# Kernel optimization log

Hardware: AMD Instinct MI355X
Metric: run time of the kernel (lower is better)

Reference implementation:

```python
"""Two layers of a hybrid decoder trunk with three parallel, gate-merged token mixers.

Each layer: x -> RMSNorm -> ONE combined input projection whose columns are split into
  A) multi-scale retention (RetNet, chunkwise-recurrent form, rotary xPos-style rotation),
  B) DeepSeek-Sparse-Attention style top-k sparse attention chosen by a light indexer,
  C) chunked gMLP spatial gating (causal 128x128 position mixing per channel group),
  a SiLU gate path per branch (Mamba-style widening) and three per-channel merge gates.
Each branch is projected to D_MODEL, the three are merged by sigmoid gates, then one
output projection is added to the residual stream.

Inputs:  x (BATCH, SEQ, D_MODEL) float32, positions (BATCH, SEQ) int32, layer-stacked weights.
Output:  (BATCH, SEQ, D_MODEL) float32.
"""
import jax, jax.numpy as jnp
from jax import lax
import numpy as np

D_MODEL = 4096
BATCH = 2
SEQ = 8192
DEPTH = 2

BRANCH_W = D_MODEL // 2
N_BRANCH = 3
RET_HEAD_DIM = 256
RET_W = BRANCH_W
RET_HEADS = RET_W // RET_HEAD_DIM
RET_CHUNK = 128
DSA_HEAD_DIM = 128
DSA_W = BRANCH_W
DSA_HEADS = DSA_W // DSA_HEAD_DIM
DSA_KV_HEADS = 4
DSA_KV_W = DSA_KV_HEADS * DSA_HEAD_DIM
IDX_HEADS = 32
IDX_DIM = 128
TOPK_MAX = 256
Q_BLOCK = 128
GM_W = BRANCH_W
GM_GROUPS = 16
GM_GROUP_DIM = GM_W // GM_GROUPS
GM_CHUNK = 128

ROPE_THETA = 10000.0
EPS = 1e-6

IN_SPLITS = (RET_W, RET_W, RET_W, RET_W,
             DSA_W, DSA_KV_W, DSA_KV_W,
             IDX_HEADS * IDX_DIM, IDX_DIM, IDX_HEADS,
             DSA_W,
             GM_W, GM_W, GM_W,
             N_BRANCH * D_MODEL)
N_IN = sum(IN_SPLITS)


def rms_norm(x, g):
    xf = x.astype(jnp.float32)
    y = xf * lax.rsqrt(jnp.mean(xf * xf, axis=-1, keepdims=True) + EPS)
    return (y * g.astype(jnp.float32)).astype(x.dtype)


def layer_norm(x, g):
    xf = x.astype(jnp.float32)
    mu = jnp.mean(xf, axis=-1, keepdims=True)
    xc = xf - mu
    y = xc * lax.rsqrt(jnp.mean(xc * xc, axis=-1, keepdims=True) + EPS)
    return (y * g.astype(jnp.float32)).astype(x.dtype)


def rope(x, pos):
    d = x.shape[-1]
    half = d // 2
    inv = 1.0 / (ROPE_THETA ** (jnp.arange(half, dtype=jnp.float32) * 2.0 / d))
    ang = pos.astype(jnp.float32)[..., None] * inv
    cos = jnp.cos(ang)[:, :, None, :]
    sin = jnp.sin(ang)[:, :, None, :]
    x1 = x[..., :half].astype(jnp.float32)
    x2 = x[..., half:].astype(jnp.float32)
    return jnp.concatenate([x1 * cos - x2 * sin, x2 * cos + x1 * sin], axis=-1).astype(x.dtype)


def retention(q, k, v, pos):
    """Multi-scale retention, chunkwise-recurrent form. q,k (B,S,H,dk), v (B,S,H,dv)."""
    B, S, H, dk = q.shape
    dv = v.shape[-1]
    C = RET_CHUNK
    N = S // C
    q = rope(q, pos).astype(jnp.float32)
    k = rope(k, pos).astype(jnp.float32) * (dk ** -0.5)
    v = v.astype(jnp.float32)
    log_g = jnp.log(1.0 - jnp.power(2.0, -5.0 - jnp.arange(H, dtype=jnp.float32)))
    n = jnp.arange(C, dtype=jnp.float32)
    diff = n[:, None] - n[None, :]
    decay = jnp.where(diff >= 0, jnp.exp(log_g[:, None, None] * jnp.maximum(diff, 0.0)), 0.0)
    xi = jnp.exp(log_g[:, None] * (n + 1.0))
    zeta = jnp.exp(log_g[:, None] * (C - 1.0 - n))
    chunk_decay = jnp.exp(log_g * C)

    def to_chunks(a):
        return a.reshape(B, N, C, H, a.shape[-1]).transpose(1, 0, 3, 2, 4)

    def step(R, qkv):
        qc, kc, vc = qkv
        inner = jnp.einsum('bhnm,bhme->bhne', jnp.einsum('bhnd,bhmd->bhnm', qc, kc) * decay, vc)
        cross = jnp.einsum('bhnd,bhde->bhne', qc * xi[..., None], R)
        R = R * chunk_decay[:, None, None] + jnp.einsum('bhmd,bhme->bhde', kc * zeta[..., None], vc)
        return R, inner + cross

    R0 = jnp.zeros((B, H, dk, dv), jnp.float32)
    _, out = lax.scan(step, R0, (to_chunks(q), to_chunks(k), to_chunks(v)))
    return out.transpose(1, 0, 3, 2, 4).reshape(B, S, H, dv)


def dsa_attention(q, k, v, q_idx, k_idx, w_idx, topk):
    """Indexer-selected sparse attention.
    q (B,S,H,dh), k/v (B,S,KVH,dh), q_idx (B,S,HI,DI), k_idx (B,S,DI), w_idx (B,S,HI)."""
    B, S, H, dh = q.shape
    KVH = k.shape[2]
    G = H // KVH
    nb = S // Q_BLOCK
    key_pos = jnp.arange(S)

    def block(args):
        qb, qib, wb, t0 = args
        t_pos = t0 + jnp.arange(Q_BLOCK)
        s = jnp.einsum('bthd,bsd->bths', qib, k_idx).astype(jnp.float32) * (IDX_DIM ** -0.5)
        w = wb.astype(jnp.float32) * (IDX_HEADS ** -0.5)
        score = jnp.einsum('bth,bths->bts', w, jax.nn.relu(s))
        causal = key_pos[None, :] <= t_pos[:, None]
        score = jnp.where(causal[None], score, -jnp.inf)
        _, sel = lax.top_k(score, topk)
        k_sel = jax.vmap(lambda kb, ib: kb[ib])(k, sel)
        v_sel = jax.vmap(lambda vb, ib: vb[ib])(v, sel)
        valid = sel <= t_pos[None, :, None]
        qg = qb.reshape(B, Q_BLOCK, KVH, G, dh)
        logits = jnp.einsum('btkgd,btskd->btkgs', qg, k_sel).astype(jnp.float32) * (dh ** -0.5)
        logits = jnp.where(valid[:, :, None, None, :], logits, -jnp.inf)
        p = jax.nn.softmax(logits, axis=-1)
        o = jnp.einsum('btkgs,btskd->btkgd', p.astype(v.dtype), v_sel)
        return o.reshape(B, Q_BLOCK, H, dh)

    def to_blocks(a):
        a = a.reshape((B, nb, Q_BLOCK) + a.shape[2:])
        return jnp.moveaxis(a, 1, 0)

    t0s = jnp.arange(nb, dtype=jnp.int32) * Q_BLOCK
    out = lax.map(block, (to_blocks(q), to_blocks(q_idx), to_blocks(w_idx), t0s))
    return jnp.moveaxis(out, 0, 1).reshape(B, S, H, dh)


def spatial_gating(u, v, g_norm, w_s, b_s):
    """Chunked causal gMLP spatial gating. u,v (B,S,GM_W); w_s (G,C,C); b_s (G,C)."""
    B, S, _ = u.shape
    C = GM_CHUNK
    N = S // C
    v = layer_norm(v, g_norm)
    vc = v.reshape(B, N, C, GM_GROUPS, GM_GROUP_DIM)
    uc = u.reshape(B, N, C, GM_GROUPS, GM_GROUP_DIM)
    w_masked = w_s * jnp.tril(jnp.ones((C, C), w_s.dtype))[None]
    mixed = jnp.einsum('gts,bnsgc->bntgc', w_masked, vc) + b_s.T[None, None, :, :, None]
    return (uc * mixed).reshape(B, S, GM_W)


def setup_inputs(seed: int = 0) -> dict:
    key = jax.random.key(seed)
    ks = jax.random.split(key, 12)
    x = jax.random.normal(ks[0], (BATCH, SEQ, D_MODEL), jnp.float32)
    offset = jax.random.randint(ks[1], (BATCH, 1), 0, 1024, dtype=jnp.int32)
    positions = (offset + jnp.arange(SEQ, dtype=jnp.int32)[None, :]).astype(jnp.int32)
    norm_gain = 1.0 + 0.02 * jax.random.normal(ks[2], (DEPTH, D_MODEL), jnp.float32)
    w_in = jax.random.normal(ks[3], (DEPTH, D_MODEL, N_IN), jnp.float32) * (D_MODEL ** -0.5)
    ret_norm_gain = 1.0 + 0.02 * jax.random.normal(ks[4], (DEPTH, RET_W), jnp.float32)
    q_norm_gain = 1.0 + 0.02 * jax.random.normal(ks[5], (DEPTH, DSA_HEAD_DIM), jnp.float32)
    k_norm_gain = 1.0 + 0.02 * jax.random.normal(ks[6], (DEPTH, DSA_HEAD_DIM), jnp.float32)
    gm_norm_gain = 1.0 + 0.02 * jax.random.normal(ks[7], (DEPTH, GM_W), jnp.float32)
    w_spatial = jax.random.normal(ks[8], (DEPTH, GM_GROUPS, GM_CHUNK, GM_CHUNK), jnp.float32) * (GM_CHUNK ** -0.5)
    b_spatial = 1.0 + 0.02 * jax.random.normal(ks[9], (DEPTH, GM_GROUPS, GM_CHUNK), jnp.float32)
    w_branch = jax.random.normal(ks[10], (DEPTH, N_BRANCH, BRANCH_W, D_MODEL), jnp.float32) * (BRANCH_W ** -0.5)
    w_out = jax.random.normal(ks[11], (DEPTH, D_MODEL, D_MODEL), jnp.float32) * (D_MODEL ** -0.5)
    return {"x": x, "positions": positions, "norm_gain": norm_gain, "w_in": w_in,
            "ret_norm_gain": ret_norm_gain, "q_norm_gain": q_norm_gain, "k_norm_gain": k_norm_gain,
            "gm_norm_gain": gm_norm_gain, "w_spatial": w_spatial, "b_spatial": b_spatial,
            "w_branch": w_branch, "w_out": w_out}


def reference(x, positions, norm_gain, w_in, ret_norm_gain, q_norm_gain, k_norm_gain,
              gm_norm_gain, w_spatial, b_spatial, w_branch, w_out):
    B, S, _ = x.shape
    topk = min(TOPK_MAX, S // 4)
    split_points = np.cumsum(IN_SPLITS)[:-1].tolist()
    for l in range(DEPTH):
        xn = rms_norm(x, norm_gain[l])
        h = jnp.einsum('bsd,dn->bsn', xn, w_in[l])
        (rq, rk, rv, rg, dq, dk, dv, iq, ik, iw, dg, gu, gv, gg, mg) = jnp.split(h, split_points, axis=-1)

        ret = retention(rq.reshape(B, S, RET_HEADS, RET_HEAD_DIM),
                        rk.reshape(B, S, RET_HEADS, RET_HEAD_DIM),
                        rv.reshape(B, S, RET_HEADS, RET_HEAD_DIM), positions)
        ret = layer_norm(ret, ret_norm_gain[l].reshape(RET_HEADS, RET_HEAD_DIM)).astype(x.dtype)
        y_ret = jax.nn.silu(rg) * ret.reshape(B, S, RET_W)

        q = rope(rms_norm(dq.reshape(B, S, DSA_HEADS, DSA_HEAD_DIM), q_norm_gain[l]), positions)
        k = rope(rms_norm(dk.reshape(B, S, DSA_KV_HEADS, DSA_HEAD_DIM), k_norm_gain[l]), positions)
        v = dv.reshape(B, S, DSA_KV_HEADS, DSA_HEAD_DIM)
        qi = rope(iq.reshape(B, S, IDX_HEADS, IDX_DIM), positions)
        ki = rope(ik[:, :, None, :], positions)[:, :, 0]
        att = dsa_attention(q, k, v, qi, ki, iw, topk)
        y_dsa = jax.nn.silu(dg) * att.reshape(B, S, DSA_W)

        sg = spatial_gating(jax.nn.gelu(gu), jax.nn.gelu(gv), gm_norm_gain[l], w_spatial[l], b_spatial[l])
        y_gm = jax.nn.silu(gg) * sg

        gates = jax.nn.sigmoid(mg).reshape(B, S, N_BRANCH, D_MODEL)
        merged = (gates[:, :, 0] * jnp.einsum('bsw,wd->bsd', y_ret, w_branch[l, 0])
                  + gates[:, :, 1] * jnp.einsum('bsw,wd->bsd', y_dsa, w_branch[l, 1])
                  + gates[:, :, 2] * jnp.einsum('bsw,wd->bsd', y_gm, w_branch[l, 2]))
        x = x + jnp.einsum('bsd,de->bse', merged, w_out[l])
    return x
```

## Files before the change

### kernel.hip

```cpp
#include <hip/hip_runtime.h>
#include <cstdio>
#include <cstdint>
#ifndef PG8_WGM
#define PG8_WGM 8
#endif
namespace pg8 {
#define PG8_LAS __attribute__((address_space(3)))
typedef unsigned short bf16_t;
typedef short bf16x8 __attribute__((ext_vector_type(8)));
typedef float f32x4 __attribute__((ext_vector_type(4)));
typedef unsigned u32x4 __attribute__((ext_vector_type(4)));
constexpr int BM = 256, BK = 64, HALF = 128, HTB = HALF * BK * 2  , STAGE_BYTES = 8 * HTB, NXCD = 8, WGM = PG8_WGM;

__host__ __device__ __forceinline__ int lds_byte(int r, int c) { const int st = (r >> 4) * 2 + (c >> 5), rr = r & 15, cc = c & 31, ob = rr * 64 + cc * 2; return st * 1024 + (ob ^ (((ob >> 9) & 1) << 5)); }
__host__ __device__ __forceinline__ void stage_rc(int b, int& R, int& C) { const int st = b / 1024, sb = b % 1024, swz = sb ^ (((sb >> 9) & 1) << 5); R = (st >> 1) * 16 + swz / 64; C = (st & 1) * 32 + (swz % 64) / 2; }
__host__ __device__ __forceinline__ int perm32(int rho) { const int n = rho >> 4, i = rho & 15; return 8 * (i >> 2) + 4 * n + (i & 3); }

struct Unit { int pm, pn; };
struct Gemm { const bf16_t* A; const bf16_t* Bt; int M, N, K; int ld = 0; };

struct StaticOrder {
    int nM, nN, nwg, G, c, limit;
    __host__ __device__ void init(int M, int N, int G_, int c_) { nM = M / BM; nN = N / BM; nwg = nM * nN; G = G_; c = c_; limit = nwg; }
    __host__ __device__ void unit_of(int L, Unit& u) const {
        int wgid = L; { const int q = nwg / NXCD, r = nwg % NXCD, xcd = wgid % NXCD, off = wgid / NXCD; wgid = (xcd < r ? xcd * (q + 1) : r * (q + 1) + (xcd - r) * q) + off; }
        const int nig = WGM * nN, gid = wgid / nig, fm = gid * WGM, gsz = (nM - fm) < WGM ? (nM - fm) : WGM;
        u.pm = fm + ((wgid % nig) % gsz); u.pn = (wgid % nig) / gsz; }
    __host__ __device__ bool next(int i, Unit& u) const {
        const long L = (long)i * G + c; if (L >= limit) return false;
        int wgid = (int)L; { const int q = nwg / NXCD, r = nwg % NXCD, xcd = wgid % NXCD, off = wgid / NXCD; wgid = (xcd < r ? xcd * (q + 1) : r * (q + 1) + (xcd - r) * q) + off; }
        const int nig = WGM * nN, gid = wgid / nig, fm = gid * WGM, gsz = (nM - fm) < WGM ? (nM - fm) : WGM;
        u.pm = fm + ((wgid % nig) % gsz); u.pn = (wgid % nig) / gsz; return true;
    }
    __device__ __forceinline__ void a_ready(const Unit&) const {}
    __device__ __forceinline__ void done(const Unit&) const {}
};

struct SplitOrder {
    StaticOrder base; int first, c;
    __device__ __forceinline__ bool next(int i, Unit& u) const { if (i > 0) return false; base.unit_of(first + (c >> 2), u); return true; }
    __device__ __forceinline__ void a_ready(const Unit&) const {}
    __device__ __forceinline__ void done(const Unit&) const {}
};
struct StaticOrderN {
    int nM, nN, nwg, G, c;
    __host__ __device__ void init(int M, int N, int G_, int c_) { nM = M / BM; nN = N / BM; nwg = nM * nN; G = G_; c = c_; }
    __host__ __device__ bool next(int i, Unit& u) const {
        const long L = (long)i * G + c; if (L >= nwg) return false;
        int wgid = (int)L; { const int q = nwg / NXCD, r = nwg % NXCD, xcd = wgid % NXCD, off = wgid / NXCD; wgid = (xcd < r ? xcd * (q + 1) : r * (q + 1) + (xcd - r) * q) + off; }
        const int nig = WGM * nM, gid = wgid / nig, fn = gid * WGM, gsz = (nN - fn) < WGM ? (nN - fn) : WGM;
        u.pn = fn + ((wgid % nig) % gsz); u.pm = (wgid % nig) / gsz; return true;
    }
    __device__ __forceinline__ void a_ready(const Unit&) const {}
    __device__ __forceinline__ void done(const Unit&) const {}
};

__device__ __forceinline__ unsigned cvt_pk_bf16(float lo, float hi) { unsigned r; asm volatile("v_cvt_pk_bf16_f32 %0, %1, %2" : "=v"(r) : "v"(lo), "v"(hi)); return r; }
typedef float f32x2 __attribute__((ext_vector_type(2)));
typedef int i32x4 __attribute__((ext_vector_type(4)));
template <int DT> __device__ __forceinline__ f32x4 mma16(const bf16x8 a, const bf16x8 b, const f32x4 c) {
    if constexpr (DT == 0) return __builtin_amdgcn_mfma_f32_16x16x32_bf16(a, b, c, 0, 0, 0);
    else return __builtin_bit_cast(f32x4, __builtin_amdgcn_mfma_i32_16x16x64_i8(__builtin_bit_cast(i32x4, a), __builtin_bit_cast(i32x4, b), __builtin_bit_cast(i32x4, c), 0, 0, 0));
}
__device__ __forceinline__ float act_apply(float x, int act) {
    float u = x;
    if (act == 2) u = 1.5957691216057308f * (x + 0.044715f * x * x * x);
    const float s = __builtin_amdgcn_rcpf(1.0f + __builtin_amdgcn_exp2f(-1.4426950408889634f * u));
    return act == 3 ? s : x * s;
}
__device__ __forceinline__ int act_of_tile(int pn) { return (pn >= 93) ? 3 : (pn >= 85) ? 1 : (pn >= 69) ? 2 : (pn >= 61) ? 1 : (pn >= 32) ? 0 : (pn >= 24) ? 1 : 0; }
// ... 247 lines not shown

constexpr size_t MiB = 1ull << 20;
constexpr size_t WS_CTL = 0, CTL_ZERO_BYTES = 1 * MiB;
constexpr size_t WIN_BYTES = (size_t)NP * DM * 2;
constexpr size_t WS_WIN = 2 * MiB;
constexpr size_t WS_WBR = WS_WIN + DEPTH * WIN_BYTES;
constexpr size_t WBR_BYTES = (size_t)DM * BW * 2;
constexpr size_t WS_WOUT = WS_WBR + DEPTH * 3 * WBR_BYTES;
constexpr size_t WOUT_BYTES = (size_t)DM * DM * 2;
constexpr size_t WS_ROPE = WS_WOUT + DEPTH * WOUT_BYTES;
constexpr size_t WS_XN = WS_ROPE + 24 * MiB;
constexpr size_t WS_H = WS_XN + 128 * MiB;
constexpr size_t WS_X1 = WS_H + (size_t)MTOK * NP * 2;
constexpr size_t WS_SC = WS_X1 + 256 * MiB;
constexpr size_t WS_SEL = WS_SC + 512 * MiB;
constexpr size_t WS_KVP = WS_SEL + 16 * MiB;
constexpr size_t WS_RST = WS_KVP + 256 * MiB;
constexpr size_t WS_SS = WS_RST + 256 * MiB;
constexpr size_t WS_OUTF = WS_SS + 64 * MiB;
constexpr size_t WS_Y = WS_OUTF + 128 * MiB;
constexpr size_t WS_M32 = WS_Y + 192 * MiB;
constexpr size_t WS_MB = WS_M32 + 256 * MiB;
constexpr size_t WS_GVS = WS_MB + 128 * MiB;
constexpr size_t WS_IQP = WS_GVS + 1 * MiB;
constexpr size_t WS_WSB = WS_IQP + 128 * MiB;
constexpr size_t WS_XQ = WS_WSB + 1 * MiB;
constexpr size_t WS_WQ = WS_WIN;
constexpr size_t WQ_BYTES = (size_t)NP * DM;
constexpr size_t WS_RSC = WS_XQ + 64 * MiB;
constexpr size_t WS_K8 = WS_RSC + 1 * MiB;
constexpr size_t WS_V8 = WS_K8 + 8 * MiB;
constexpr size_t WS_END = WS_V8 + 8 * MiB;
constexpr int CW_BAR = 4096;
constexpr int CW_TK = 1024;
constexpr int CW_QIDX = 64;
constexpr int LDS_BYTES = 147456;
constexpr int MISC_OFF = LDS_BYTES - 256;

#define GAS __attribute__((address_space(1)))
#define LAS __attribute__((address_space(3)))
typedef unsigned short bf16;
typedef unsigned v4u __attribute__((ext_vector_type(4)));
typedef float f32x4 __attribute__((ext_vector_type(4)));
typedef float f32x16 __attribute__((ext_vector_type(16)));
typedef short bf16x8 __attribute__((ext_vector_type(8)));
constexpr int NG = 3 * DM;
constexpr int NIN_BF = NIN - NG;
#define LDS_WAIT() asm volatile("s_waitcnt lgkmcnt(0)" ::: "memory")
#define VM_WAIT() asm volatile("s_waitcnt vmcnt(0)" ::: "memory")
__device__ __forceinline__ float bf2f(unsigned short b) { return __uint_as_float(((unsigned)b) << 16); }
__device__ __forceinline__ unsigned f2bf(float f) { unsigned u = __float_as_uint(f); return (u + 0x7fffu + ((u >> 16) & 1u)) >> 16; }
__device__ __forceinline__ unsigned pk2(float lo, float hi) { return f2bf(lo) | (f2bf(hi) << 16); }
__device__ __forceinline__ float lo16(unsigned w) { return __uint_as_float(w << 16); }
__device__ __forceinline__ float hi16(unsigned w) { return __uint_as_float(w & 0xffff0000u); }
__device__ __forceinline__ int lane_now() { int l = (int)__builtin_amdgcn_mbcnt_hi(~0u, __builtin_amdgcn_mbcnt_lo(~0u, 0u)); asm volatile("" : "+v"(l)); return l; }
template <int O> __device__ __forceinline__ float shx(float v) {
    if constexpr (O < 32) return __int_as_float(__builtin_amdgcn_ds_swizzle(__float_as_int(v), (O << 10) | 0x1f));
    else return __int_as_float(__builtin_amdgcn_ds_bpermute((lane_now() ^ O) << 2, __float_as_int(v)));
}
__device__ __forceinline__ unsigned sh_up(unsigned v, int o) { return (unsigned)__builtin_amdgcn_ds_bpermute((lane_now() - o) << 2, (int)v); }
__device__ __forceinline__ unsigned sh_idx(unsigned v, int src) { return (unsigned)__builtin_amdgcn_ds_bpermute(src << 2, (int)v); }
__device__ __forceinline__ float wave_sum(float v) { v += shx<1>(v); v += shx<2>(v); v += shx<4>(v); v += shx<8>(v); v += shx<16>(v); v += shx<32>(v); return v; }
__device__ __forceinline__ float wave_max(float v) { v = fmaxf(v, shx<1>(v)); v = fmaxf(v, shx<2>(v)); v = fmaxf(v, shx<4>(v)); v = fmaxf(v, shx<8>(v)); v = fmaxf(v, shx<16>(v)); v = fmaxf(v, shx<32>(v)); return v; }

#define XB_TMO      128
#define XB_XCNT(j)  (256  + 64 * (j))
// ... 206 lines not shown
__device__ __forceinline__ void loadh(const bf16* hp, const LAS float* csl, float rsc, int col, float (&x)[8]) {
    unpack8(*(const v4u*)(hp + col), x); const f32x4 k0 = *(const LAS f32x4*)(csl + col), k1 = *(const LAS f32x4*)(csl + col + 4);
#pragma unroll
    for (int e = 0; e < 4; ++e) { x[e] *= rsc * k0[e]; x[4 + e] *= rsc * k1[e]; }
}
__device__ __forceinline__ void scaleh(const v4u raw, const LAS float* csl, float rsc, int col, float (&x)[8]) {
    unpack8(raw, x); const f32x4 k0 = *(const LAS f32x4*)(csl + col), k1 = *(const LAS f32x4*)(csl + col + 4);
#pragma unroll
    for (int e = 0; e < 4; ++e) { x[e] *= rsc * k0[e]; x[4 + e] *= rsc * k1[e]; }
}
template <int ACT> __device__ __forceinline__ void prep_seg(bf16* hp, const LAS float* csl, float rsc, int c0, int c1, int lane) {
    for (int col = c0 + lane * 8; col < c1; col += 512) { float x[8]; loadh(hp, csl, rsc, col, x);
        if (ACT != 0) {
#pragma unroll
            for (int e = 0; e < 8; ++e) x[e] = pg8::act_apply(x[e], ACT); }
        *(v4u*)(hp + col) = pack8(x); }
}
__device__ __forceinline__ void ph_prep(const Args& a, const Ctx& c, int l) {
    bf16* H = (bf16*)(a.ws + WS_H);
    const float* cosT = (const float*)(a.ws + WS_ROPE); const float* sinT = cosT + (size_t)MTOK * 128;
    const float* cos1 = cosT + (size_t)MTOK * 256; const float* sin1 = cosT + (size_t)MTOK * 320;
    const float* qg = a.in[IN_QNG] + l * 128; const float* kg = a.in[IN_KNG] + l * 128;
    float* GVS = (float*)(a.ws + WS_GVS); bf16* IQP = (bf16*)(a.ws + WS_IQP); unsigned char* K8 = (unsigned char*)(a.ws + WS_K8);
    const float* rsl = (const float*)(a.ws + WS_RSC) + (size_t)l * MTOK; const float* csg = (const float*)(a.ws + WS_RSC) + DEPTH * MTOK + l * NP;
    const LAS float* csl = (const LAS float*)c.lds;
    for (int i = c.tid; i < C_GG / 4; i += NWAVES * 64) *(LAS f32x4*)(c.lds + 16 * i) = *(const f32x4*)(csg + 4 * i);
    __syncthreads();
    const int gw = c.bx * NWAVES + c.wave, NGW = c.G * NWAVES, lane = c.lane;
    const int i2 = 8 * (lane & 15), h2 = lane >> 4;
    const int i1 = 8 * (lane & 7), h1 = lane >> 3;
    float gq0[8], gq1[8], gk0[8], gk1[8];
#pragma unroll
    for (int e = 0; e < 8; ++e) { gq0[e] = qg[i1 + e]; gq1[e] = qg[i1 + 64 + e]; gk0[e] = kg[i1 + e]; gk1[e] = kg[i1 + 64 + e]; }
    for (int m = gw; m < MTOK; m += NGW) {
        bf16* hp = H + (size_t)m * NP;
        const float rsc = rsl[m] * 1024.0f;
        float c2[8], s2[8], c1[8], s1[8];
        { const f32x4 a0 = *(const f32x4*)(cosT + (size_t)m * 128 + i2), a1 = *(const f32x4*)(cosT + (size_t)m * 128 + i2 + 4), b0 = *(const f32x4*)(sinT + (size_t)m * 128 + i2), b1 = *(const f32x4*)(sinT + (size_t)m * 128 + i2 + 4);
          const f32x4 d0 = *(const f32x4*)(cos1 + (size_t)m * 64 + i1), d1 = *(const f32x4*)(cos1 + (size_t)m * 64 + i1 + 4), e0 = *(const f32x4*)(sin1 + (size_t)m * 64 + i1), e1 = *(const f32x4*)(sin1 + (size_t)m * 64 + i1 + 4);
#pragma unroll
          for (int e = 0; e < 4; ++e) { c2[e] = a0[e]; c2[4 + e] = a1[e]; s2[e] = b0[e]; s2[4 + e] = b1[e]; c1[e] = d0[e]; c1[4 + e] = d1[e]; s1[e] = e0[e]; s1[4 + e] = e1[e]; } }
        v4u ra[4][2], rb[3][2], rdv;
#pragma unroll
        for (int it = 0; it < 4; ++it) { const int col = C_RQ + (4 * it + h2) * 256 + i2; ra[it][0] = *(const v4u*)(hp + col); ra[it][1] = *(const v4u*)(hp + col + 128); }
#pragma unroll
        for (int it = 0; it < 3; ++it) { const int hd = 8 * it + h1 < 20 ? 8 * it + h1 : 19, col = C_DQ + hd * 128 + i1; rb[it][0] = *(const v4u*)(hp + col); rb[it][1] = *(const v4u*)(hp + col + 64); }
        rdv = *(const v4u*)(hp + C_DV + lane * 8);
#pragma unroll
        for (int it = 0; it < 4; ++it) {
            const int col = C_RQ + (4 * it + h2) * 256 + i2; const float sc = it < 2 ? 1.0f : 0.0625f;
            float x1[8], x2[8], y1[8], y2[8]; scaleh(ra[it][0], csl, rsc, col, x1); scaleh(ra[it][1], csl, rsc, col + 128, x2);
#pragma unroll
            for (int e = 0; e < 8; ++e) { y1[e] = (x1[e] * c2[e] - x2[e] * s2[e]) * sc; y2[e] = (x2[e] * c2[e] + x1[e] * s2[e]) * sc; }
            *(v4u*)(hp + col) = pack8(y1); *(v4u*)(hp + col + 128) = pack8(y2);
        }
#pragma unroll
        for (int it = 0; it < 3; ++it) {
            const int hd = 8 * it + h1;
            if (hd < 20) { const int col = C_DQ + hd * 128 + i1;
                float x1[8], x2[8], y1[8], y2[8]; scaleh(rb[it][0], csl, rsc, col, x1); scaleh(rb[it][1], csl, rsc, col + 64, x2);
                float ss = 0.f;
#pragma unroll
                for (int e = 0; e < 8; ++e) ss += x1[e] * x1[e] + x2[e] * x2[e];
                ss += shx<1>(ss); ss += shx<2>(ss); ss += shx<4>(ss);
                const float r = 1.0f / sqrtf(ss * (1.0f / 128.0f) + EPS);
#pragma unroll
                for (int e = 0; e < 8; ++e) { const float u1 = x1[e] * r * (hd < 16 ? gq0[e] : gk0[e]), u2 = x2[e] * r * (hd < 16 ? gq1[e] : gk1[e]);
// ... 7 lines not shown
        v4u rc[5][2], rgv[4], riw;
#pragma unroll
        for (int it = 0; it < 5; ++it) { const int hd = 8 * it + h1 < 33 ? 8 * it + h1 : 32, col = C_IQ + hd * 128 + i1; rc[it][0] = *(const v4u*)(hp + col); rc[it][1] = *(const v4u*)(hp + col + 64); }
#pragma unroll
        for (int j = 0; j < 4; ++j) rgv[j] = *(const v4u*)(hp + C_GV + (lane + 64 * j) * 8);
        riw = *(const v4u*)(hp + C_IW + (lane & 3) * 8);
#pragma unroll
        for (int it = 0; it < 5; ++it) {
            const int hd = 8 * it + h1;
            if (hd < 33) { const int col = C_IQ + hd * 128 + i1;
                float x1[8], x2[8], y1[8], y2[8]; scaleh(rc[it][0], csl, rsc, col, x1); scaleh(rc[it][1], csl, rsc, col + 64, x2);
#pragma unroll
                for (int e = 0; e < 8; ++e) { y1[e] = x1[e] * c1[e] - x2[e] * s1[e]; y2[e] = x2[e] * c1[e] + x1[e] * s1[e]; }
                if (hd < 32) { *(v4u*)(iqp + ((lane & 7) * 32 + hd) * 8) = pack8(y1); *(v4u*)(iqp + ((8 + (lane & 7)) * 32 + hd) * 8) = pack8(y2); }
                else { *(v4u*)(hp + col) = pack8(y1); *(v4u*)(hp + col + 64) = pack8(y2); } }
        }
        if (lane < 4) { float x[8]; scaleh(riw, csl, rsc, C_IW + lane * 8, x); *(v4u*)(hp + C_IW + lane * 8) = pack8(x); }
        {
            float v[32]; float s = 0.f;
#pragma unroll
            for (int j = 0; j < 4; ++j) { float x[8]; scaleh(rgv[j], csl, rsc, C_GV + (lane + 64 * j) * 8, x);
#pragma unroll
                for (int e = 0; e < 8; ++e) { x[e] = pg8::act_apply(x[e], 2); }
                const v4u w = pack8(x); *(v4u*)(hp + C_GV + (lane + 64 * j) * 8) = w;
                unpack8(w, x);
#pragma unroll
                for (int e = 0; e < 8; ++e) { v[8 * j + e] = x[e]; s += x[e]; } }
            const float mean = wave_sum(s) * (1.0f / 2048.0f); float q = 0.f;
#pragma unroll
            for (int j = 0; j < 32; ++j) { const float d = v[j] - mean; q += d * d; }
            const float rstd = 1.0f / sqrtf(wave_sum(q) * (1.0f / 2048.0f) + EPS);
            if (lane == 0) { GVS[2 * m] = mean; GVS[2 * m + 1] = rstd; }
        }
    }
}

typedef short s16x4 __attribute__((ext_vector_type(4)));
__device__ __forceinline__ float ret_logg(int h) { return logf(1.0f - exp2f(-5.0f - (float)h)); }
constexpr int RP = 528;
__device__ __forceinline__ bf16x8 tr8(const LAS unsigned char* p0, const LAS unsigned char* p1) {
    const s16x4 v0 = __builtin_amdgcn_ds_read_tr16_b64_v4i16((LAS s16x4*)p0), v1 = __builtin_amdgcn_ds_read_tr16_b64_v4i16((LAS s16x4*)p1);
    return (bf16x8){v0[0], v0[1], v0[2], v0[3], v1[0], v1[1], v1[2], v1[3]};
}
__device__ __forceinline__ void ph_ret_kv(const Args& a, const Ctx& c, int l, int u0, int ustep) {
    const bf16* H = (const bf16*)(a.ws + WS_H); float* KVT = (float*)(a.ws + WS_KVP);
    const float* rsl = (const float*)(a.ws + WS_RSC) + (size_t)l * MTOK; const float* csl = (const float*)(a.ws + WS_RSC) + DEPTH * MTOK + l * NP;
    LAS unsigned char* Kt = c.lds; LAS unsigned char* Vt = c.lds + 128 * RP;
    const int lane = c.lane, w = c.wave, tl = lane & 15, lg = lane >> 4, qq = (lane & 15) >> 2, pp = lane & 3;
    for (int u = u0; u < 1024; u += ustep) {
        const int b = u >> 9, h = (u >> 6) & 7, ck = u & 63, tok0 = b * SEQ + ck * 128;
        const float lgg = ret_logg(h);
#pragma unroll
        for (int i = 0; i < 8; ++i) { const int id = c.tid + 512 * i, row = id >> 5, ch = id & 31;
            *(LAS v4u*)(Kt + row * RP + ch * 16) = *(const v4u*)(H + (size_t)(tok0 + row) * NP + C_RK + h * 256 + ch * 8);
            const v4u x = *(const v4u*)(H + (size_t)(tok0 + row) * NP + C_RV + h * 256 + ch * 8);
            const float z = expf(lgg * (float)(127 - row)) * (rsl[tok0 + row] * 1024.0f);
            const f32x4 k0 = *(const f32x4*)(csl + C_RV + h * 256 + ch * 8), k1 = *(const f32x4*)(csl + C_RV + h * 256 + ch * 8 + 4);
            v4u o; o.x = pk2(lo16(x.x) * z * k0[0], hi16(x.x) * z * k0[1]); o.y = pk2(lo16(x.y) * z * k0[2], hi16(x.y) * z * k0[3]); o.z = pk2(lo16(x.z) * z * k1[0], hi16(x.z) * z * k1[1]); o.w = pk2(lo16(x.w) * z * k1[2], hi16(x.w) * z * k1[3]);
            *(LAS v4u*)(Vt + row * RP + ch * 16) = o; }
        __syncthreads();
        float* Ku = KVT + ((size_t)u << 16);
#pragma unroll 1
        for (int dh = 0; dh < 2; ++dh) {
            f32x4 acc[2][8];
#pragma unroll
            for (int i = 0; i < 2; ++i)
// ... 44 lines not shown
    LAS unsigned char* Kt = c.lds; LAS unsigned char* Vt = c.lds + 128 * RP;
    const int lane = c.lane, w = c.wave, tl = lane & 15, lg = lane >> 4, qq = (lane & 15) >> 2, pp = lane & 3;
    for (int u = c.bx; u < 1024; u += c.G) {
        const int b = u >> 9, h = (u >> 6) & 7, ck = u & 63, tok0 = b * SEQ + ck * 128;
        const float lgg = ret_logg(h);
        unsigned wb0 = (unsigned)((c.tid >> 5) * RP + (c.tid & 31) * 16), rb0 = (unsigned)(tl * RP + lg * 16);
        asm volatile("" : "+v"(wb0), "+v"(rb0)); unsigned wb1 = wb0 + 128 * RP, rb1 = rb0 + 128 * RP;
        asm volatile("" : "+v"(wb1), "+v"(rb1));
        {
            const char* Ru = (const char*)(RT + ((size_t)u << 16)); v4u rr[16]; const unsigned to = (unsigned)c.tid * 16u;
#pragma unroll
            for (int i = 0; i < 16; ++i) rr[i] = *(const v4u*)(Ru + i * 8192 + (size_t)to);
#pragma unroll
            for (int i = 0; i < 16; ++i) *(LAS v4u*)(c.lds + (i < 8 ? wb0 : wb1) + (i & 7) * 16 * RP) = rr[i];
        }
        __builtin_amdgcn_sched_barrier(0);
        const int n = 16 * w + tl;
        bf16x8 qf[8];
#pragma unroll
        for (int ks = 0; ks < 8; ++ks) qf[ks] = *(const bf16x8*)(H + (size_t)(tok0 + n) * NP + C_RQ + h * 256 + 32 * ks + 8 * lg);
        v4u kst[8], vst[8];
        { const unsigned ko = (unsigned)(((c.tid >> 5) * NP + (c.tid & 31) * 8) * 2);
#pragma unroll
          for (int i = 0; i < 8; ++i) { const char* kb_ = (const char*)(H + (size_t)(tok0 + 16 * i) * NP + C_RK + h * 256);
            kst[i] = *(const v4u*)(kb_ + (size_t)ko); vst[i] = *(const v4u*)(kb_ + (C_RV - C_RK) * 2 + (size_t)ko); } }
        __syncthreads();
        f32x4 acc[16];
#pragma unroll
        for (int et = 0; et < 16; ++et) { f32x4 s = {0.f, 0.f, 0.f, 0.f};
#pragma unroll
            for (int ks = 0; ks < 8; ++ks) { const bf16x8 rf = *(const LAS bf16x8*)(c.lds + (et < 8 ? rb0 : rb1) + (et & 7) * 16 * RP + 64 * ks); s = __builtin_amdgcn_mfma_f32_16x16x32_bf16(rf, qf[ks], s, 0, 0, 0); }
            acc[et] = s * expf(lgg * (float)(n + 1)); }
        __builtin_amdgcn_sched_barrier(0);
        const f32x4 vk0 = *(const f32x4*)(csl + C_RV + h * 256 + (c.tid & 31) * 8), vk1 = *(const f32x4*)(csl + C_RV + h * 256 + (c.tid & 31) * 8 + 4);
        __syncthreads();
#pragma unroll
        for (int i = 0; i < 8; ++i) { *(LAS v4u*)(c.lds + wb0 + i * 16 * RP) = kst[i];
            float xv[8]; unpack8(vst[i], xv);
#pragma unroll
            for (int e = 0; e < 4; ++e) { xv[e] *= vk0[e]; xv[4 + e] *= vk1[e]; }
            *(LAS v4u*)(c.lds + wb1 + i * 16 * RP) = pack8(xv); }
        __syncthreads();
        s16x4 P[8];
#pragma unroll
        for (int mt = 0; mt < 8; ++mt) { P[mt] = (s16x4){0, 0, 0, 0};
            if (mt <= w) { f32x4 s = {0.f, 0.f, 0.f, 0.f};
#pragma unroll
                for (int ks = 0; ks < 8; ++ks) { const bf16x8 kf = *(const LAS bf16x8*)(Kt + (16 * mt + tl) * RP + (32 * ks + 8 * lg) * 2); s = __builtin_amdgcn_mfma_f32_16x16x32_bf16(kf, qf[ks], s, 0, 0, 0); }
                float pv[4]; const f32x4 rs4 = *(const f32x4*)(rsl + tok0 + 16 * mt + 4 * lg);
#pragma unroll
                for (int e = 0; e < 4; ++e) { const int m = 16 * mt + 4 * lg + e; pv[e] = (m <= n) ? s[e] * expf(lgg * (float)(n - m)) * (rs4[e] * 1024.0f) : 0.f; }
                typedef unsigned u32x2 __attribute__((ext_vector_type(2)));
                const u32x2 pw = {pk2(pv[0], pv[1]), pk2(pv[2], pv[3])}; P[mt] = __builtin_bit_cast(s16x4, pw); } }
#pragma unroll
        for (int mt = 0; mt < 8; ++mt) { if (mt <= w) {
#pragma unroll
            for (int et = 0; et < 16; ++et) { const s16x4 vf = __builtin_amdgcn_ds_read_tr16_b64_v4i16((LAS s16x4*)(Vt + (16 * mt + 4 * lg + qq) * RP + (16 * et + 4 * pp) * 2));
                acc[et] = __builtin_amdgcn_mfma_f32_16x16x16bf16_1k(vf, P[mt], acc[et], 0, 0, 0); } } }
        {
            float s = 0.f;
#pragma unroll
            for (int et = 0; et < 16; ++et) s += (acc[et][0] + acc[et][1]) + (acc[et][2] + acc[et][3]);
            s += shx<16>(s); s += shx<32>(s);
            const float mean = s * (1.0f / 256.0f); float q = 0.f;
#pragma unroll
            for (int et = 0; et < 16; ++et) { acc[et] = acc[et] - mean; q += (acc[et][0] * acc[et][0] + acc[et][1] * acc[et][1]) + (acc[et][2] * acc[et][2] + acc[et][3] * acc[et][3]); }
            q += shx<16>(q); q += shx<32>(q);
            const float rstd = 1.0f / sqrtf(q * (1.0f / 256.0f) + EPS);
            const size_t tok = (size_t)(tok0 + n); const float rsc = rsl[tok] * 1024.0f;
#pragma unroll
            for (int eb = 0; eb < 4; ++eb) {
                f32x4 gnq[4], kcq[4]; unsigned long long rgq[4];
#pragma unroll
                for (int ee = 0; ee < 4; ++ee) { const int col = h * 256 + 16 * (4 * eb + ee) + 4 * lg;
                    gnq[ee] = *(const f32x4*)(rng + col); rgq[ee] = *(const unsigned long long*)(H + tok * NP + C_RG + col); kcq[ee] = *(const f32x4*)(csl + C_RG + col); }
                unsigned olo[4], ohi[4];
#pragma unroll
                for (int ee = 0; ee < 4; ++ee) { const int et = 4 * eb + ee; const f32x4 gn = gnq[ee], kc = kcq[ee];
                    const unsigned rl = (unsigned)rgq[ee], rh = (unsigned)(rgq[ee] >> 32);
                    const float g0 = pg8::act_apply(lo16(rl) * rsc * kc[0], 1), g1 = pg8::act_apply(hi16(rl) * rsc * kc[1], 1), g2 = pg8::act_apply(lo16(rh) * rsc * kc[2], 1), g3 = pg8::act_apply(hi16(rh) * rsc * kc[3], 1);
                    olo[ee] = pk2(acc[et][0] * rstd * gn[0] * g0, acc[et][1] * rstd * gn[1] * g1); ohi[ee] = pk2(acc[et][2] * rstd * gn[2] * g2, acc[et][3] * rstd * gn[3] * g3); }
#pragma unroll
                for (int ep = 0; ep < 2; ++ep) {
                    const v4u w = swap16_pair(olo[2 * ep], ohi[2 * ep], olo[2 * ep + 1], ohi[2 * ep + 1]);
// ... 454 lines not shown
#ifndef REPM
#define REPM 0
#endif
#define NREP(bit) ((REPM & (bit)) ? 2 : 1)
#ifndef PHM
#define PHM 0xffff
#endif
__global__ void __launch_bounds__(NWAVES * 64, 2) mk_fwd(Args args) {
    extern __shared__ __attribute__((aligned(16))) unsigned char lds_raw[];
    Ctx c; c.lds = (LAS unsigned char*)lds_raw; c.tid = threadIdx.x; c.lane = c.tid & 63; c.wave = __builtin_amdgcn_readfirstlane(c.tid >> 6); c.G = gridDim.x; c.bx = blockIdx.x;
#define FRESH() do { int t_ = threadIdx.x; asm volatile("" : "+v"(t_)); c.tid = t_; c.lane = t_ & 63; c.wave = __builtin_amdgcn_readfirstlane(t_ >> 6); } while (0)
    volatile LAS unsigned* MISC = (volatile LAS unsigned*)(c.lds + MISC_OFF);
    if (c.tid < 64) MISC[c.tid] = 0u;
    __syncthreads();
    unsigned* ctl = (unsigned*)(args.ws + WS_CTL);
#if MK_PER_PHASE
    XcdBarrier bar; bar.bar = ctl + CW_BAR; bar.x = 0; bar.st = nullptr;
#define GRID_BAR() do { } while (0)
#else
    XcdBarrier bar = xcd_barrier_post(ctl + CW_BAR, MISC + 8);
#define GRID_BAR() xcd_barrier(bar)
#endif
    const int lo = args.ph_lo, hi = args.ph_hi;
#define IN(k) (lo <= (k) && (k) < hi)
#define SEAM(k) do { if (IN(k) && IN((k) + 1)) GRID_BAR(); } while (0)
    bf16* const H = (bf16*)(args.ws + WS_H);
    if (IN(0)) { if (PHM & 1) for (int rep = 0; rep < NREP(1); ++rep) { FRESH(); ph_prologue(args, c); } if (PHM & 2) { FRESH(); ph_norm(args, c, 0); } } SEAM(0);
    for (int l = 0; l < DEPTH; ++l) {
        const int p0 = 1 + 8 * l;
        if (l > 0) { if (IN(p0 + 0)) { if (PHM & 2) for (int rep = 0; rep < NREP(2); ++rep) { FRESH(); ph_norm(args, c, l); } } SEAM(p0 + 0); }
        if (IN(p0 + 1) && (PHM & 4)) for (int rep = 0; rep < NREP(4); ++rep) {
            pg8::Gemm g{(const bf16*)(args.ws + WS_XQ), (const bf16*)(args.ws + WS_WQ + (size_t)l * WQ_BYTES), MTOK, NP, DM / 2};
            pg8::StaticOrder S; S.init(MTOK, NP, c.G, c.bx); pg8::EpiGate E{H, NP};
            pg8::gemm_phase<pg8::EpiGate, pg8::StaticOrder, true, true, 1>(c.lds, g, S, E);
        } SEAM(p0 + 1);
        if (IN(p0 + 2)) { if (PHM & 8) { FRESH(); ph_prep(args, c, l); } } SEAM(p0 + 2);
        if (IN(p0 + 3)) {
            const bool split = (c.G & 31) == 0; const bool memrole = !split || ((c.bx >> 3) & 3) == 0;
            const int mu0 = split ? (c.bx & 7) + 8 * (c.bx >> 5) : c.bx, mus = split ? c.G >> 2 : c.G;
            if (memrole) { if (PHM & 16) for (int rep = 0; rep < NREP(16); ++rep) { FRESH(); ph_ret_kv(args, c, l, mu0, mus); } if (PHM & 64) for (int rep = 0; rep < NREP(64); ++rep) { FRESH(); ph_gmlp(args, c, l, mu0, mus); } }
            if (PHM & 32) for (int rep = 0; rep < NREP(32); ++rep) { FRESH(); ph_idx_scores(args, c, l, rep); } } SEAM(p0 + 3);
        if (IN(p0 + 4)) {
            const bool split = (c.G & 31) == 0; const bool memrole = !split || ((c.bx >> 3) & 3) == 0;
            if (memrole) { if (PHM & 128) for (int rep = 0; rep < NREP(128); ++rep) { FRESH(); ph_ret_scan(args, c, split ? (c.bx & 7) + 8 * (c.bx >> 5) : c.bx, split ? c.G >> 2 : c.G); } }
            if (PHM & 256) { FRESH(); ph_topk(args, c, l); } } SEAM(p0 + 4);
        if (IN(p0 + 5)) { if (PHM & 512) for (int rep = 0; rep < NREP(512); ++rep) { FRESH(); ph_ret_out(args, c, l); } if (PHM & 1024) for (int rep = 0; rep < NREP(1024); ++rep) { FRESH(); ph_dsa_attn(args, c, l); } } SEAM(p0 + 5);
        if (IN(p0 + 6) && (PHM & 2048)) for (int rep = 0; rep < NREP(2048); ++rep) {
            const bf16* Y = (const bf16*)(args.ws + WS_Y); const bf16* WB = (const bf16*)(args.ws + WS_WBR + (size_t)l * 3 * WBR_BYTES);
            bf16* MB = (bf16*)(args.ws + WS_MB);
            const float* rsl = (const float*)(args.ws + WS_RSC) + (size_t)l * MTOK; const float* csl = (const float*)(args.ws + WS_RSC) + DEPTH * MTOK + l * NP;
            pg8::StaticOrder S; S.init(MTOK, DM, c.G, c.bx);
            { pg8::Gemm g{Y, WB, MTOK, DM, BW}; pg8::EpiMerge<0> E{H + C_MG, NP, MB, DM, rsl, csl + C_MG}; pg8::gemm_phase<pg8::EpiMerge<0>, pg8::StaticOrder, true, true>(c.lds, g, S, E); }
            { pg8::Gemm g{Y + (size_t)MTOK * BW, WB + (size_t)DM * BW, MTOK, DM, BW}; pg8::EpiMerge<1> E{H + C_MG + DM, NP, MB, DM, rsl, csl + C_MG + DM}; pg8::gemm_phase<pg8::EpiMerge<1>, pg8::StaticOrder, true, true>(c.lds, g, S, E); }
            { pg8::Gemm g{Y + (size_t)2 * MTOK * BW, WB + (size_t)2 * DM * BW, MTOK, DM, BW}; pg8::EpiMerge<2> E{H + C_MG + 2 * DM, NP, MB, DM, rsl, csl + C_MG + 2 * DM}; pg8::gemm_phase<pg8::EpiMerge<2>, pg8::StaticOrder, true, true>(c.lds, g, S, E); }
        } SEAM(p0 + 6);
        if (IN(p0 + 7) && (PHM & 4096)) for (int rep = 0; rep < NREP(4096); ++rep) {
            pg8::Gemm g{(const bf16*)(args.ws + WS_MB), (const bf16*)(args.ws + WS_WOUT + (size_t)l * WOUT_BYTES), MTOK, DM, DM};
            pg8::StaticOrder S; S.init(MTOK, DM, c.G, c.bx);
            pg8::EpiRes E{(l == 0) ? args.in[IN_X] : (const float*)(args.ws + WS_X1), (l == DEPTH - 1) ? args.out : (float*)(args.ws + WS_X1), DM};
            pg8::gemm_phase<pg8::EpiRes, pg8::StaticOrder, true, true>(c.lds, g, S, E);
        } SEAM(p0 + 7);
    }
#undef IN
#undef SEAM
}

extern "C" void kernel_launch(void* const* d_in, const int* in_sizes, int n_in, void* d_out, int out_size, void* d_ws, size_t ws_size, hipStream_t stream) {
    static int grid = 0;
    if (grid == 0) {
// ... 23 lines not shown
```

Measured before the change: 10.33 ms.

## Overlap GEMM tail tiles with prep phase via dynamic per-XCD row queue

The input-projection GEMM's leftover tail tiles (beyond a whole multiple of the grid) are moved out of the GEMM phase and run one per workgroup at the start of the prep phase, removing a tail-imbalance wait at the grid barrier. The prep phase then takes token rows dynamically from per-XCD atomic counters so that workgroups that ran a tail tile do fewer rows. The retention per-token scale is also moved from the score matrix onto V when it is staged into LDS. This adds atomic traffic, and it relies on the counters being reset and on prep rows not reading H rows that tail tiles are still writing, which is not obviously guaranteed.

```diff
diff --git a/kernel.hip b/kernel.hip
--- a/kernel.hip
+++ b/kernel.hip
@@ -36,6 +36,12 @@
     __device__ __forceinline__ void done(const Unit&) const {}
 };
 
+struct OneUnit {
+    StaticOrder base; int L;
+    __device__ __forceinline__ bool next(int i, Unit& u) const { if (i > 0 || L >= base.nwg) return false; base.unit_of(L, u); return true; }
+    __device__ __forceinline__ void a_ready(const Unit&) const {}
+    __device__ __forceinline__ void done(const Unit&) const {}
+};
 struct SplitOrder {
     StaticOrder base; int first, c;
     __device__ __forceinline__ bool next(int i, Unit& u) const { if (i > 0) return false; base.unit_of(first + (c >> 2), u); return true; }
@@ -349,6 +355,7 @@
 constexpr size_t WS_V8 = WS_K8 + 8 * MiB;
 constexpr size_t WS_END = WS_V8 + 8 * MiB;
 constexpr int CW_BAR = 4096;
+constexpr int CW_PQ = 2048;
 constexpr int CW_TK = 1024;
 constexpr int CW_QIDX = 64;
 constexpr int LDS_BYTES = 147456;
@@ -621,7 +628,12 @@
     float gq0[8], gq1[8], gk0[8], gk1[8];
 #pragma unroll
     for (int e = 0; e < 8; ++e) { gq0[e] = qg[i1 + e]; gq1[e] = qg[i1 + 64 + e]; gk0[e] = kg[i1 + e]; gk1[e] = kg[i1 + 64 + e]; }
-    for (int m = gw; m < MTOK; m += NGW) {
+    const bool dyn = (c.G & 7) == 0; unsigned* ctr = (unsigned*)(a.ws + WS_CTL) + CW_PQ + (l * 8 + (c.bx & 7)) * 16;
+    unsigned pq = 0u;
+    if (dyn) { if (lane == 0) pq = __hip_atomic_fetch_add(ctr, 1u, __ATOMIC_RELAXED, __HIP_MEMORY_SCOPE_AGENT); pq = (unsigned)__builtin_amdgcn_readfirstlane((int)pq); }
+    for (int m = dyn ? (int)pq * 8 + (c.bx & 7) : gw; dyn ? pq < 2048u : m < MTOK; ) {
+        unsigned pqn = 0u;
+        if (dyn && lane == 0) pqn = __hip_atomic_fetch_add(ctr, 1u, __ATOMIC_RELAXED, __HIP_MEMORY_SCOPE_AGENT);
         bf16* hp = H + (size_t)m * NP;
         const float rsc = rsl[m] * 1024.0f;
         float c2[8], s2[8], c1[8], s1[8];
@@ -695,6 +707,7 @@
             const float rstd = 1.0f / sqrtf(wave_sum(q) * (1.0f / 2048.0f) + EPS);
             if (lane == 0) { GVS[2 * m] = mean; GVS[2 * m + 1] = rstd; }
         }
+        if (dyn) { pq = (unsigned)__builtin_amdgcn_readfirstlane((int)pqn); m = (int)pq * 8 + (c.bx & 7); } else m += NGW;
     }
 }
 
@@ -805,13 +818,16 @@
             for (int ks = 0; ks < 8; ++ks) { const bf16x8 rf = *(const LAS bf16x8*)(c.lds + (et < 8 ? rb0 : rb1) + (et & 7) * 16 * RP + 64 * ks); s = __builtin_amdgcn_mfma_f32_16x16x32_bf16(rf, qf[ks], s, 0, 0, 0); }
             acc[et] = s * expf(lgg * (float)(n + 1)); }
         __builtin_amdgcn_sched_barrier(0);
+        float vrs[8];
+#pragma unroll
+        for (int i = 0; i < 8; ++i) vrs[i] = rsl[tok0 + (c.tid >> 5) + 16 * i] * 1024.0f;
         const f32x4 vk0 = *(const f32x4*)(csl + C_RV + h * 256 + (c.tid & 31) * 8), vk1 = *(const f32x4*)(csl + C_RV + h * 256 + (c.tid & 31) * 8 + 4);
         __syncthreads();
 #pragma unroll
         for (int i = 0; i < 8; ++i) { *(LAS v4u*)(c.lds + wb0 + i * 16 * RP) = kst[i];
-            float xv[8]; unpack8(vst[i], xv);
-#pragma unroll
-            for (int e = 0; e < 4; ++e) { xv[e] *= vk0[e]; xv[4 + e] *= vk1[e]; }
+            float xv[8]; unpack8(vst[i], xv); const float rv_ = vrs[i];
+#pragma unroll
+            for (int e = 0; e < 4; ++e) { xv[e] *= rv_ * vk0[e]; xv[4 + e] *= rv_ * vk1[e]; }
             *(LAS v4u*)(c.lds + wb1 + i * 16 * RP) = pack8(xv); }
         __syncthreads();
         s16x4 P[8];
@@ -820,9 +836,9 @@
             if (mt <= w) { f32x4 s = {0.f, 0.f, 0.f, 0.f};
 #pragma unroll
                 for (int ks = 0; ks < 8; ++ks) { const bf16x8 kf = *(const LAS bf16x8*)(Kt + (16 * mt + tl) * RP + (32 * ks + 8 * lg) * 2); s = __builtin_amdgcn_mfma_f32_16x16x32_bf16(kf, qf[ks], s, 0, 0, 0); }
-                float pv[4]; const f32x4 rs4 = *(const f32x4*)(rsl + tok0 + 16 * mt + 4 * lg);
-#pragma unroll
-                for (int e = 0; e < 4; ++e) { const int m = 16 * mt + 4 * lg + e; pv[e] = (m <= n) ? s[e] * expf(lgg * (float)(n - m)) * (rs4[e] * 1024.0f) : 0.f; }
+                float pv[4];
+#pragma unroll
+                for (int e = 0; e < 4; ++e) { const int m = 16 * mt + 4 * lg + e; pv[e] = (m <= n) ? s[e] * expf(lgg * (float)(n - m)) : 0.f; }
                 typedef unsigned u32x2 __attribute__((ext_vector_type(2)));
                 const u32x2 pw = {pk2(pv[0], pv[1]), pk2(pv[2], pv[3])}; P[mt] = __builtin_bit_cast(s16x4, pw); } }
 #pragma unroll
@@ -1343,9 +1359,17 @@
         if (IN(p0 + 1) && (PHM & 4)) for (int rep = 0; rep < NREP(4); ++rep) {
             pg8::Gemm g{(const bf16*)(args.ws + WS_XQ), (const bf16*)(args.ws + WS_WQ + (size_t)l * WQ_BYTES), MTOK, NP, DM / 2};
             pg8::StaticOrder S; S.init(MTOK, NP, c.G, c.bx); pg8::EpiGate E{H, NP};
+            if ((c.G & 7) == 0) S.limit = (S.nwg / c.G) * c.G;
             pg8::gemm_phase<pg8::EpiGate, pg8::StaticOrder, true, true, 1>(c.lds, g, S, E);
         } SEAM(p0 + 1);
-        if (IN(p0 + 2)) { if (PHM & 8) { FRESH(); ph_prep(args, c, l); } } SEAM(p0 + 2);
+        if (IN(p0 + 2)) {
+            if ((PHM & 4) && (c.G & 7) == 0) {
+                pg8::Gemm g{(const bf16*)(args.ws + WS_XQ), (const bf16*)(args.ws + WS_WQ + (size_t)l * WQ_BYTES), MTOK, NP, DM / 2};
+                pg8::OneUnit S1; S1.base.init(MTOK, NP, c.G, c.bx); S1.L = (S1.base.nwg / c.G) * c.G + c.bx; pg8::EpiGate E{H, NP};
+                FRESH(); pg8::gemm_phase<pg8::EpiGate, pg8::OneUnit, true, true, 1>(c.lds, g, S1, E);
+                __syncthreads();
+            }
+            if (PHM & 8) { FRESH(); ph_prep(args, c, l); } } SEAM(p0 + 2);
         if (IN(p0 + 3)) {
             const bool split = (c.G & 31) == 0; const bool memrole = !split || ((c.bx >> 3) & 3) == 0;
             const int mu0 = split ? (c.bx & 7) + 8 * (c.bx >> 5) : c.bx, mus = split ? c.G >> 2 : c.G;
```

Result: no change. 10.20 ms (-1.3%).
